# Performance work log

Hardware: AMD Instinct MI355X
Metric: run time of the kernel (lower is better)

## Reference

```python
"""Hybrid decoder trunk: DEPTH post-norm (DeepNorm) layers, each with a parallel head-group
token mixer (multi-head latent attention group + differential attention group) fed by one
combined input projection and merged by concatenation into one output projection, followed by
a channel mixer that alternates dense SwiGLU (even layers) and top-2-of-8 expert SwiGLU (odd layers).

Inputs:  x (BATCH, SEQ, D_MODEL) float32 plus parameters (see setup_inputs).
Output:  (BATCH, SEQ, D_MODEL) float32.
"""
import math
import jax, jax.numpy as jnp
from jax import lax

D_MODEL = 1024
BATCH = 4
SEQ = 4096
DEPTH = 4

MLA_HEADS = 4
MLA_NOPE = 128
MLA_ROPE = 64
MLA_V = 128
MLA_Q_RANK = 384
MLA_KV_RANK = 256
ROPE_THETA = 10000.0
DIFF_HEADS = 4
DIFF_QK = 64
DIFF_V = 2 * DIFF_QK
MIX_WIDTH = MLA_HEADS * MLA_V + DIFF_HEADS * DIFF_V
IN_SIZES = (MLA_Q_RANK, MLA_KV_RANK, MLA_ROPE,
            DIFF_HEADS * 2 * DIFF_QK, DIFF_HEADS * 2 * DIFF_QK, DIFF_HEADS * DIFF_V)
IN_COLS = MLA_Q_RANK + MLA_KV_RANK + MLA_ROPE + 3 * DIFF_HEADS * 2 * DIFF_QK
NUM_BUCKETS = 32
MAX_DISTANCE = 128
D_FF_DENSE = 2816
N_EXPERTS = 8
TOP_K = 2
D_FF_EXPERT = 3584
N_DENSE = (DEPTH + 1) // 2
N_MOE = DEPTH // 2
DN_ALPHA = (2 * DEPTH) ** 0.25
DN_BETA = (8 * DEPTH) ** -0.25
BLOCK_Q = 128


def layer_norm(x, g, b, eps=1e-5):
    xf = x.astype(jnp.float32)
    mu = jnp.mean(xf, -1, keepdims=True)
    var = jnp.mean(jnp.square(xf - mu), -1, keepdims=True)
    return ((xf - mu) * lax.rsqrt(var + eps) * g.astype(jnp.float32) + b.astype(jnp.float32)).astype(x.dtype)


def rms_norm(x, g, eps):
    xf = x.astype(jnp.float32)
    return (xf * lax.rsqrt(jnp.mean(jnp.square(xf), -1, keepdims=True) + eps) * g.astype(jnp.float32)).astype(x.dtype)


def rope_tables(seq):
    pos = jnp.arange(seq, dtype=jnp.float32)
    inv = 1.0 / (ROPE_THETA ** (jnp.arange(0, MLA_ROPE, 2, dtype=jnp.float32) / MLA_ROPE))
    ang = pos[:, None] * inv[None, :]
    return jnp.cos(ang), jnp.sin(ang)


def apply_rope(x, cos, sin):
    xf = x.astype(jnp.float32)
    x1, x2 = jnp.split(xf, 2, axis=-1)
    return jnp.concatenate([x1 * cos - x2 * sin, x2 * cos + x1 * sin], -1).astype(x.dtype)


def t5_causal_bucket(n):
    """n: non-negative int32 distance (query - key) -> bucket in [0, NUM_BUCKETS)."""
    max_exact = NUM_BUCKETS // 2
    nf = jnp.maximum(n, 1).astype(jnp.float32)
    large = max_exact + (jnp.log(nf / max_exact) / math.log(MAX_DISTANCE / max_exact)
                         * (NUM_BUCKETS - max_exact)).astype(jnp.int32)
    large = jnp.minimum(large, NUM_BUCKETS - 1)
    return jnp.where(n < max_exact, n, large)


def _block_positions(q0, seq):
    qpos = q0 + jnp.arange(BLOCK_Q)
    kpos = jnp.arange(seq)
    return qpos, kpos, kpos[None, :] <= qpos[:, None]


def mla_attention(q_nope, q_rope, k_nope, k_rope, v):
    """q_nope (B,S,H,NOPE), q_rope (B,S,H,ROPE), k_nope (B,S,H,NOPE), k_rope (B,S,ROPE), v (B,S,H,V)."""
    b, s, h, dv = v.shape
    scale = (MLA_NOPE + MLA_ROPE) ** -0.5

    def block(q0):
        qn = lax.dynamic_slice_in_dim(q_nope, q0, BLOCK_Q, 1)
        qr = lax.dynamic_slice_in_dim(q_rope, q0, BLOCK_Q, 1)
        logits = (jnp.einsum('bqhd,bkhd->bhqk', qn, k_nope).astype(jnp.float32)
                  + jnp.einsum('bqhd,bkd->bhqk', qr, k_rope).astype(jnp.float32)) * scale
        _, _, mask = _block_positions(q0, s)
        p = jax.nn.softmax(jnp.where(mask, logits, -jnp.inf), axis=-1).astype(v.dtype)
        return jnp.einsum('bhqk,bkhd->bqhd', p, v)

    out = lax.map(block, jnp.arange(s // BLOCK_Q) * BLOCK_Q)
    return jnp.moveaxis(out, 0, 1).reshape(b, s, h, dv)


def diff_attention(q, k, v, bias_dist, lam):
    """q,k (B,S,H,2,QK), v (B,S,H,V), bias_dist (S,H) f32 bias per distance, lam scalar f32."""
    b, s, h, dv = v.shape
    scale = DIFF_QK ** -0.5

    def block(q0):
        qb = lax.dynamic_slice_in_dim(q, q0, BLOCK_Q, 1)
        logits = jnp.einsum('bqhcd,bkhcd->bhcqk', qb, k).astype(jnp.float32) * scale
        qpos, kpos, mask = _block_positions(q0, s)
        rel = jnp.maximum(qpos[:, None] - kpos[None, :], 0)
        bias = jnp.transpose(bias_dist[rel], (2, 0, 1))
        logits = jnp.where(mask, logits + bias[None, :, None], -jnp.inf)
        p = jax.nn.softmax(logits, axis=-1)
        a = (p[:, :, 0] - lam * p[:, :, 1]).astype(v.dtype)
        return jnp.einsum('bhqk,bkhd->bqhd', a, v)

    out = lax.map(block, jnp.arange(s // BLOCK_Q) * BLOCK_Q)
    return jnp.moveaxis(out, 0, 1).reshape(b, s, h, dv)


def hybrid_mixer(x, w_in, q_norm, kv_norm, w_uq, w_uk, w_uv, lam_params, diff_norm, w_o,
                 cos, sin, bias_dist, lambda_init):
    b, s, _ = x.shape
    h = x @ w_in
    splits, acc = [], 0
    for size in IN_SIZES[:-1]:
        acc += size
        splits.append(acc)
    c_q, c_kv, k_r, dq, dk, dv = jnp.split(h, splits, axis=-1)

    q = (rms_norm(c_q, q_norm, 1e-6) @ w_uq).reshape(b, s, MLA_HEADS, MLA_NOPE + MLA_ROPE)
    q_nope = q[..., :MLA_NOPE]
    q_rope = apply_rope(q[..., MLA_NOPE:], cos[None, :, None], sin[None, :, None])
    c_kv = rms_norm(c_kv, kv_norm, 1e-6)
    k_nope = (c_kv @ w_uk).reshape(b, s, MLA_HEADS, MLA_NOPE)
    v_mla = (c_kv @ w_uv).reshape(b, s, MLA_HEADS, MLA_V)
    k_rope = apply_rope(k_r, cos[None], sin[None])
    mla_out = mla_attention(q_nope, q_rope, k_nope, k_rope, v_mla).reshape(b, s, MLA_HEADS * MLA_V)

    lp = lam_params.astype(jnp.float32)
    lam = jnp.exp(jnp.sum(lp[0] * lp[1])) - jnp.exp(jnp.sum(lp[2] * lp[3])) + lambda_init
    dq = dq.reshape(b, s, DIFF_HEADS, 2, DIFF_QK)
    dk = dk.reshape(b, s, DIFF_HEADS, 2, DIFF_QK)
    dv = dv.reshape(b, s, DIFF_HEADS, DIFF_V)
    d_out = diff_attention(dq, dk, dv, bias_dist, lam)
    d_out = rms_norm(d_out, diff_norm, 1e-5) * (1.0 - lambda_init)

    merged = jnp.concatenate([mla_out, d_out.reshape(b, s, DIFF_HEADS * DIFF_V)], axis=-1)
    return merged @ w_o


def swiglu(x, wg, wu, wd):
    return (jax.nn.silu(x @ wg) * (x @ wu)) @ wd


def moe_swiglu(x, router, wg, wu, wd):
    b, s, d = x.shape
    xf = x.reshape(b * s, d)
    logits = (xf @ router).astype(jnp.float32)
    top_v, top_i = lax.top_k(logits, TOP_K)
    gates = jax.nn.softmax(top_v, axis=-1)
    dense_g = jnp.sum(jax.nn.one_hot(top_i, N_EXPERTS, dtype=jnp.float32) * gates[..., None], axis=1).astype(x.dtype)
    y = jnp.zeros_like(xf)
    for e in range(N_EXPERTS):
        y = y + dense_g[:, e:e + 1] * swiglu(xf, wg[e], wu[e], wd[e])
    return y.reshape(b, s, d)


def setup_inputs(seed: int = 0) -> dict:
    key = jax.random.key(seed)
    ks = jax.random.split(key, 24)

    def nrm(k, shape, scale):
        return jax.random.normal(k, shape, jnp.float32) * scale

    col_scale = jnp.concatenate([jnp.ones((IN_COLS - DIFF_HEADS * DIFF_V,), jnp.float32),
                                 jnp.full((DIFF_HEADS * DIFF_V,), DN_BETA, jnp.float32)])
    return {
        "x": nrm(ks[0], (BATCH, SEQ, D_MODEL), 1.0),
        "rel_bias": nrm(ks[1], (NUM_BUCKETS, DIFF_HEADS), 0.5),
        "w_in": nrm(ks[2], (DEPTH, D_MODEL, IN_COLS), D_MODEL ** -0.5) * col_scale,
        "mla_q_norm": 1.0 + nrm(ks[3], (DEPTH, MLA_Q_RANK), 0.02),
        "mla_kv_norm": 1.0 + nrm(ks[4], (DEPTH, MLA_KV_RANK), 0.02),
        "mla_w_uq": nrm(ks[5], (DEPTH, MLA_Q_RANK, MLA_HEADS * (MLA_NOPE + MLA_ROPE)), MLA_Q_RANK ** -0.5),
        "mla_w_uk": nrm(ks[6], (DEPTH, MLA_KV_RANK, MLA_HEADS * MLA_NOPE), MLA_KV_RANK ** -0.5),
        "mla_w_uv": nrm(ks[7], (DEPTH, MLA_KV_RANK, MLA_HEADS * MLA_V), MLA_KV_RANK ** -0.5 * DN_BETA),
        "diff_lambda": nrm(ks[8], (DEPTH, 4, DIFF_QK), 0.1),
        "diff_norm": 1.0 + nrm(ks[9], (DEPTH, DIFF_V), 0.02),
        "w_o": nrm(ks[10], (DEPTH, MIX_WIDTH, D_MODEL), MIX_WIDTH ** -0.5 * DN_BETA),
        "ln1_g": 1.0 + nrm(ks[11], (DEPTH, D_MODEL), 0.02),
        "ln1_b": nrm(ks[12], (DEPTH, D_MODEL), 0.02),
        "ln2_g": 1.0 + nrm(ks[13], (DEPTH, D_MODEL), 0.02),
        "ln2_b": nrm(ks[14], (DEPTH, D_MODEL), 0.02),
        "ffn_w_gate": nrm(ks[15], (N_DENSE, D_MODEL, D_FF_DENSE), D_MODEL ** -0.5 * DN_BETA),
        "ffn_w_up": nrm(ks[16], (N_DENSE, D_MODEL, D_FF_DENSE), D_MODEL ** -0.5 * DN_BETA),
        "ffn_w_down": nrm(ks[17], (N_DENSE, D_FF_DENSE, D_MODEL), D_FF_DENSE ** -0.5 * DN_BETA),
        "moe_router": nrm(ks[18], (N_MOE, D_MODEL, N_EXPERTS), D_MODEL ** -0.5),
        "moe_w_gate": nrm(ks[19], (N_MOE, N_EXPERTS, D_MODEL, D_FF_EXPERT), D_MODEL ** -0.5 * DN_BETA),
        "moe_w_up": nrm(ks[20], (N_MOE, N_EXPERTS, D_MODEL, D_FF_EXPERT), D_MODEL ** -0.5 * DN_BETA),
        "moe_w_down": nrm(ks[21], (N_MOE, N_EXPERTS, D_FF_EXPERT, D_MODEL), D_FF_EXPERT ** -0.5 * DN_BETA),
    }


def reference(x, rel_bias, w_in, mla_q_norm, mla_kv_norm, mla_w_uq, mla_w_uk, mla_w_uv,
              diff_lambda, diff_norm, w_o, ln1_g, ln1_b, ln2_g, ln2_b,
              ffn_w_gate, ffn_w_up, ffn_w_down, moe_router, moe_w_gate, moe_w_up, moe_w_down):
    seq = x.shape[1]
    cos, sin = rope_tables(seq)
    bias_dist = rel_bias.astype(jnp.float32)[t5_causal_bucket(jnp.arange(seq))]
    for l in range(DEPTH):
        lambda_init = 0.8 - 0.6 * math.exp(-0.3 * l)
        mix = hybrid_mixer(x, w_in[l], mla_q_norm[l], mla_kv_norm[l], mla_w_uq[l], mla_w_uk[l],
                           mla_w_uv[l], diff_lambda[l], diff_norm[l], w_o[l],
                           cos, sin, bias_dist, lambda_init)
        x = layer_norm(DN_ALPHA * x + mix, ln1_g[l], ln1_b[l])
        if l % 2 == 0:
            f = swiglu(x, ffn_w_gate[l // 2], ffn_w_up[l // 2], ffn_w_down[l // 2])
        else:
            f = moe_swiglu(x, moe_router[l // 2], moe_w_gate[l // 2], moe_w_up[l // 2], moe_w_down[l // 2])
        x = layer_norm(DN_ALPHA * x + f, ln2_g[l], ln2_b[l])
    return x
```

## Files before the change

### kernel.hip

```cpp
#include <hip/hip_runtime.h>
#include <hip/hip_cooperative_groups.h>
#include <cstdint>
#include <cstdio>
#include <cmath>
namespace cg = cooperative_groups;

#ifndef PIPE_MLA
#define PIPE_MLA true
#endif
#ifndef PIPE_DIFF
#define PIPE_DIFF true
#endif
#ifndef MK_SPLIT
#define MK_SPLIT 0
#endif

#define LAS __attribute__((address_space(3)))
typedef unsigned short bf16_t;
typedef short bf16x8 __attribute__((ext_vector_type(8)));
typedef short s16x4 __attribute__((ext_vector_type(4)));
typedef float f32x2 __attribute__((ext_vector_type(2)));
typedef float f32x4 __attribute__((ext_vector_type(4)));
typedef float f32x16 __attribute__((ext_vector_type(16)));
typedef unsigned u32x2 __attribute__((ext_vector_type(2)));
// ... 664 lines not shown
struct MapWuq { const float* W;
    __device__ __forceinline__ bool contig(int n0) const { return (n0 % 192) < 128; }
    __device__ __forceinline__ void operator()(int n, const float*& src, int& ld, float& sc) const {
        ld = 768; sc = 0.07216878364870323f * LOG2E;
        const int hh = n / 192, j = n % 192; int c = j;
        if (j >= 128) { const int jj = j - 128, i = jj >> 1; c = 128 + ((jj & 1) ? 32 + i : i); }
        src = W + hh * 192 + c; } };
struct MapWukv { const float* Wk; const float* Wv;
    __device__ __forceinline__ bool contig(int) const { return true; }
    __device__ __forceinline__ void operator()(int n, const float*& src, int& ld, float& sc) const { ld = 512; sc = 1.f; src = n < 512 ? Wk + n : Wv + (n - 512); } };
struct MapPlain { const float* W; int N;
    __device__ __forceinline__ bool contig(int) const { return true; }
    __device__ __forceinline__ void operator()(int n, const float*& src, int& ld, float& sc) const { ld = N; sc = 1.f; src = W + n; } };
struct MapGU { const float* Wg; const float* Wu; int F;
    __device__ __forceinline__ bool contig(int) const { return true; }
    __device__ __forceinline__ void operator()(int n, const float*& src, int& ld, float& sc) const { ld = F; sc = 1.f; const int pn = n >> 8, j = n & 255; src = (j < 128) ? Wg + pn * 128 + j : Wu + pn * 128 + (j - 128); } };

__device__ __forceinline__ void cvt_moe(const Args& a, int ml, LAS float* scr, int gw, int NGW, int lane) {
    asm volatile("" : "+v"(lane));
    constexpr int I_GU = (DM / 64) * (2 * FFE / 32), I_D = (FFE / 64) * (DM / 32), I_E = I_GU + I_D;
    const float* wg = gfp(a.in[oi(19)]) + (size_t)ml * NEXP * DM * FFE; const float* wu = gfp(a.in[oi(20)]) + (size_t)ml * NEXP * DM * FFE; const float* wd = gfp(a.in[oi(21)]) + (size_t)ml * NEXP * FFE * DM;
    unsigned char* wsl = opq(a.ws); bf16_t* mgu = (bf16_t*)(wsl + WS_MGU); bf16_t* md = (bf16_t*)(wsl + WS_MD);
    for (int it = gw; it < NEXP * I_E; it += NGW) {
        const int e = it / I_E; int r = it % I_E;
        if (r < I_GU) { MapGU f{wg + (size_t)e * DM * FFE, wu + (size_t)e * DM * FFE, FFE}; cvt_item<MapGU, true>(f, nullptr, DM, (bf16_t*)((unsigned char*)mgu + (size_t)e * 2 * FFE * DM), scr, r, 2 * FFE / 32, lane, W8_GU); }
        else { r -= I_GU; MapPlain f{wd + (size_t)e * FFE * DM, DM}; cvt_item<MapPlain, true>(f, nullptr, FFE, (bf16_t*)((unsigned char*)md + (size_t)e * DM * FFE), scr, r, DM / 32, lane, W8_D); }
    }
}

template <int MODE, bool ROUTE, bool OUT8 = false, bool NOX = false, bool WRY = false>
__device__ __forceinline__ void ln_pass(const Args& a, const ystream_t* Ysrc, const float* Xres, const float* g, const float* b, float* Xout, bf16_t* XB,
                                        const float* router, unsigned* cnt, int gw, int NGW, int lane, LAS unsigned char* lds_, const float* g1 = nullptr, const float* b1 = nullptr, int stslot = 20) {
    asm volatile("" : "+v"(lane));
    unsigned char* wsl = opq(a.ws);
    const bf16_t* oslot = (const bf16_t*)(wsl + WS_OSLOT); const bf16_t* oslot2 = (const bf16_t*)(wsl + WS_OSLOT2);
    f32x4* route = (f32x4*)(wsl + WS_ROUTE);
    const int* slots = (const int*)(wsl + WS_ROUTE + 512 * 1024);
    float* st = (float*)(wsl + WS_SS);
    unsigned long long pk = 0ull;
#pragma unroll 2
    for (int m = gw; m < M; m += NGW) {
        f32x4 v[4];
        if constexpr (MODE == 0) {
#pragma unroll
            for (int j = 0; j < 4; ++j) v[j] = ld4h(Ysrc + (size_t)m * DM + (lane + 64 * j) * 4);
        } else {
            const f32x4 rt = route[m]; const int s1 = slots[2 * m], s2 = slots[2 * m + 1];
            const float mu1 = st[(size_t)m * 32 + 20], rs1 = st[(size_t)m * 32 + 21];
#pragma unroll
            for (int j = 0; j < 4; ++j) { const f32x4 yv1 = ld4h(Ysrc + (size_t)m * DM + (lane + 64 * j) * 4);
                const f32x4 xv = (yv1 - mu1) * rs1 * *((const f32x4*)g1 + lane + 64 * j) + *((const f32x4*)b1 + lane + 64 * j);
                const unsigned o1 = *((const unsigned*)((const unsigned char*)oslot + (size_t)s1 * DM) + lane + 64 * j), o2 = *((const unsigned*)((const unsigned char*)oslot + (size_t)s2 * DM) + lane + 64 * j);
                const unsigned p1 = *((const unsigned*)((const unsigned char*)oslot2 + (size_t)s1 * DM) + lane + 64 * j), p2 = *((const unsigned*)((const unsigned char*)oslot2 + (size_t)s2 * DM) + lane + 64 * j);
                const f32x2 a1l = __builtin_amdgcn_cvt_pk_f32_fp8((int)o1, false), a1h = __builtin_amdgcn_cvt_pk_f32_fp8((int)o1, true), b1l = __builtin_amdgcn_cvt_pk_f32_fp8((int)p1, false), b1h = __builtin_amdgcn_cvt_pk_f32_fp8((int)p1, true);
                const f32x2 a2l = __builtin_amdgcn_cvt_pk_f32_fp8((int)o2, false), a2h = __builtin_amdgcn_cvt_pk_f32_fp8((int)o2, true), b2l = __builtin_amdgcn_cvt_pk_f32_fp8((int)p2, false), b2h = __builtin_amdgcn_cvt_pk_f32_fp8((int)p2, true);
                const float g1s = rt[2] * (1.0f / O8), g2s = rt[3] * (1.0f / O8);
                f32x4 r;
                r[0] = xv[0] * DN_ALPHA + g1s * (a1l.x + b1l.x) + g2s * (a2l.x + b2l.x);
                r[1] = xv[1] * DN_ALPHA + g1s * (a1l.y + b1l.y) + g2s * (a2l.y + b2l.y);
                r[2] = xv[2] * DN_ALPHA + g1s * (a1h.x + b1h.x) + g2s * (a2h.x + b2h.x);
                r[3] = xv[3] * DN_ALPHA + g1s * (a1h.y + b1h.y) + g2s * (a2h.y + b2h.y);
                if constexpr (WRY) st4h((ystream_t*)Ysrc + (size_t)m * DM + (lane + 64 * j) * 4, r);
                v[j] = r; }
        }
        float s = 0.f;
#pragma unroll
        for (int j = 0; j < 4; ++j) s += (v[j][0] + v[j][1]) + (v[j][2] + v[j][3]);
        const float mean = wave_sum(s) * (1.f / DM); float s2 = 0.f;
#pragma unroll
        for (int j = 0; j < 4; ++j) { v[j] = v[j] - mean; s2 += (v[j][0] * v[j][0] + v[j][1] * v[j][1]) + (v[j][2] * v[j][2] + v[j][3] * v[j][3]); }
        const float rstd = __builtin_amdgcn_rsqf(wave_sum(s2) * (1.f / DM) + 1e-5f);
#pragma unroll
        for (int j = 0; j < 4; ++j) { const f32x4 gv = *((const f32x4*)g + lane + 64 * j), bv = *((const f32x4*)b + lane + 64 * j);
            v[j] = v[j] * rstd * gv + bv;
            if constexpr (!NOX) *((f32x4*)(Xout + (size_t)m * DM) + lane + 64 * j) = v[j];
            if constexpr (OUT8) { *((unsigned*)((unsigned char*)XB + (size_t)m * DM) + lane + 64 * j) = cvt4_fp8(v[j][0], v[j][1], v[j][2], v[j][3]); }
            else if (XB) { u32x2 w; w.x = cvt_pk_bf16(v[j][0], v[j][1]); w.y = cvt_pk_bf16(v[j][2], v[j][3]); *((u32x2*)(XB + (size_t)m * DM) + lane + 64 * j) = w; } }
        if constexpr (NOX) { if (lane == 0) { st[(size_t)m * 32 + stslot] = mean; st[(size_t)m * 32 + stslot + 1] = rstd; } }
        if constexpr (ROUTE) {
            float lg[8];
#pragma unroll
            for (int e = 0; e < 8; ++e) lg[e] = 0.f;
#pragma unroll
            for (int j = 0; j < 4; ++j)
#pragma unroll
                for (int q = 0; q < 4; ++q) { const int k = (lane + 64 * j) * 4 + q; const f32x4 r0 = *(const f32x4*)(router + (size_t)k * 8), r1 = *(const f32x4*)(router + (size_t)k * 8 + 4); const float xv = v[j][q];
                    lg[0] += xv * r0[0]; lg[1] += xv * r0[1]; lg[2] += xv * r0[2]; lg[3] += xv * r0[3]; lg[4] += xv * r1[0]; lg[5] += xv * r1[1]; lg[6] += xv * r1[2]; lg[7] += xv * r1[3]; }
#pragma unroll
            for (int e = 0; e < 8; ++e) lg[e] = wave_sum(lg[e]);
            int e1 = 0; float v1 = lg[0];
#pragma unroll
            for (int e = 1; e < 8; ++e) if (lg[e] > v1) { v1 = lg[e]; e1 = e; }
            int e2 = -1; float v2 = -__builtin_inff();
#pragma unroll
            for (int e = 0; e < 8; ++e) if (e != e1 && lg[e] > v2) { v2 = lg[e]; e2 = e; }
            const float g2 = 1.0f / (1.0f + __expf(v1 - v2)), g1 = 1.0f - g2;
            if (lane == 0) { f32x4 rt; rt[0] = __int_as_float(e1); rt[1] = __int_as_float(e2); rt[2] = g1; rt[3] = g2; route[m] = rt; }
            pk += (1ull << (8 * e1)) + (1ull << (8 * e2));
        }
    }
    if constexpr (ROUTE) {
        LAS unsigned* lc = (LAS unsigned*)(lds_ + 131072);
        const bool w0 = (gw & 7) == 0;
        if (w0 && lane < 8) lc[lane] = 0u;
        __syncthreads();
        if (lane < 8) atomicAdd((unsigned*)(lc + lane), (unsigned)((pk >> (8 * lane)) & 255ull));
        __syncthreads();
        if (w0 && lane < 8) atomicAdd(cnt + lane, lc[lane]);
    }
}

#define XB_TMO      128
#define XB_XCNT(j)  (256  + 64 * (j))
#define XB_XSUB(j)  (1280 + 64 * (j))
#define XB_XGEN(j)  (2304 + 64 * (j))
#define XB_TOP      3328
#define XB_TOPGEN   3392
#define XCD_BAR_WORDS 3456
#define XB_SPIN_CAP (1u << 22)
__device__ __forceinline__ unsigned xb_ld(unsigned* p)              { return __hip_atomic_load(p, __ATOMIC_RELAXED, __HIP_MEMORY_SCOPE_AGENT); }
__device__ __forceinline__ unsigned xb_add(unsigned* p, unsigned v) { return __hip_atomic_fetch_add(p, v, __ATOMIC_RELAXED, __HIP_MEMORY_SCOPE_AGENT); }
__device__ __forceinline__ unsigned xb_xcc_id() { return (unsigned)__builtin_amdgcn_s_getreg((3 << 11) | 20) & 0xFu; }
#define XB_SPIN(cond, bar) do { unsigned _sp = 0; while (cond) { __builtin_amdgcn_s_sleep(1); \
    if ((++_sp & 255u) == 0u) { if (xb_ld(&(bar)[XB_TMO])) break; if (_sp > XB_SPIN_CAP) { atomicAdd(&(bar)[XB_TMO], 1u); break; } } } } while (0)
struct XcdBarrier { unsigned* bar; unsigned x; volatile LAS unsigned* st; };
__device__ __forceinline__ XcdBarrier xcd_barrier_post(unsigned* bar, volatile LAS unsigned* st) {
    XcdBarrier b; b.bar = bar; b.x = xb_xcc_id(); b.st = st;
    if (threadIdx.x == 0) (void)xb_add(&bar[XB_XCNT(b.x)], 1u);
    return b;
}
__device__ __forceinline__ void xcd_barrier_complete(unsigned* bar, unsigned x, unsigned& nloc, unsigned& nx) {
    const unsigned G = gridDim.x * gridDim.y * gridDim.z;
    unsigned sum, cnt, mine, sp = 0u;
    for (;;) {
        sum = 0u; cnt = 0u; mine = 0u;
#pragma unroll
        for (unsigned j = 0; j < 16; ++j) { const unsigned c = xb_ld(&bar[XB_XCNT(j)]); sum += c; cnt += (c > 0u) ? 1u : 0u; mine = (j == x) ? c : mine; }
        if (sum == G) break;
        __builtin_amdgcn_s_sleep(1);
        if ((++sp & 255u) == 0u) { if (xb_ld(&bar[XB_TMO])) break; if (sp > XB_SPIN_CAP) { atomicAdd(&bar[XB_TMO], 1u); break; } }
    }
    nloc = mine > 0u ? mine : 1u; nx = cnt > 0u ? cnt : 1u;
}
__device__ __forceinline__ void xcd_barrier(const XcdBarrier& b) {
    asm volatile("s_waitcnt vmcnt(0)" ::: "memory");
    __syncthreads();
    if (threadIdx.x == 0) {
        unsigned* bar = b.bar;
        __builtin_amdgcn_s_waitcnt(0);
        unsigned nloc = b.st[0], nx = b.st[1];
        if (nloc == 0u) { xcd_barrier_complete(bar, b.x, nloc, nx); b.st[0] = nloc; b.st[1] = nx; }
        const unsigned old = xb_add(&bar[XB_XSUB(b.x)], 1u);
        const unsigned gen = old / nloc;
        if (old + 1u == (gen + 1u) * nloc) {
            __builtin_amdgcn_fence(__ATOMIC_RELEASE, "agent");
            asm volatile("s_waitcnt vmcnt(0)" ::: "memory");
            const unsigned og = xb_add(&bar[XB_TOP], 1u);
            const unsigned tg = og / nx;
            if (og + 1u == (tg + 1u) * nx) xb_add(&bar[XB_TOPGEN], 1u);
            else XB_SPIN(xb_ld(&bar[XB_TOPGEN]) == tg, bar);
            __builtin_amdgcn_fence(__ATOMIC_ACQUIRE, "agent");
            xb_add(&bar[XB_XGEN(b.x)], 1u);
            asm volatile("s_waitcnt vmcnt(0)" ::: "memory");
        } else {
            XB_SPIN(xb_ld(&bar[XB_XGEN(b.x)]) == gen, bar);
            __builtin_amdgcn_fence(__ATOMIC_ACQUIRE, "agent");
            asm volatile("s_waitcnt vmcnt(0)" ::: "memory");
        }
    }
    __syncthreads();
}
constexpr int CW_BAR = 16384;

__global__ void __launch_bounds__(512, 2) mega_fwd(Args a) {
    extern __shared__ __attribute__((aligned(16))) unsigned char lds_raw[];
    LAS unsigned char* lds = (LAS unsigned char*)lds_raw;
    cg::grid_group grid = cg::this_grid();
    const int tid = threadIdx.x, wave = __builtin_amdgcn_readfirstlane(tid >> 6);
#define FRESH_LANE(name) int name = threadIdx.x; asm volatile("" : "+v"(name)); name &= 63
    const int G = gridDim.x, bx = blockIdx.x;
    const int vcu = (G % 8 == 0) ? (bx % 8) * (G / 8) + bx / 8 : bx;
    const int gw = vcu * 8 + wave, NGW = G * 8;
#define ws opq(a.ws)
#define ctl ((unsigned*)(ws + WS_CTL))
#define tab ((float*)(ws + WS_TAB))
#define ssq ((float*)(ws + WS_SS))
#define sskv ((float*)(ws + WS_SS))
#define WinT ((bf16_t*)(ws + WS_WIN))
#define WuqT ((bf16_t*)(ws + WS_WUQ))
#define WukvT ((bf16_t*)(ws + WS_WUKV))
#define WoT ((bf16_t*)(ws + WS_WO))
#define WguT ((bf16_t*)(ws + WS_WGU))
#define WdT ((bf16_t*)(ws + WS_WD))
#define MguT ((bf16_t*)(ws + WS_MGU))
#define MdT ((bf16_t*)(ws + WS_MD))
#define Xf ((float*)(ws + WS_X))
#define XB ((bf16_t*)(ws + WS_XB))
#define Y ((ystream_t*)(ws + WS_Y))
#define Hb ((bf16_t*)(ws + WS_H))
#define QMb ((bf16_t*)(ws + WS_QM))
#define KVb ((bf16_t*)(ws + WS_KVB))
#define MRG ((bf16_t*)(ws + WS_MRG))
#define O0buf ((float*)(ws + WS_O0))
#define O1buf ((float*)(ws + WS_O0 + 32 * MiB))
#define ACT ((bf16_t*)(ws + WS_ACT))
#define XG ((bf16_t*)(ws + WS_XG))
#define MACT ((bf16_t*)(ws + WS_MACT))
#define OSLOT ((bf16_t*)(ws + WS_OSLOT))
    LAS float* scr = (LAS float*)(lds + wave * 16384);

    volatile LAS unsigned* bst = (volatile LAS unsigned*)(lds + LDS_BYTES - 64);
    if (tid < 2) bst[tid] = 0u;
    __syncthreads();
    XcdBarrier xbar = xcd_barrier_post((unsigned*)(ws + WS_CTL) + CW_BAR, bst);
    int ph = 0;
    const int lo = a.ph_lo, hi = a.ph_hi;
#ifndef EN
#define EN 0xFFFFF
#endif
#ifndef REP
#define REP 0
#endif
#define PH_BEGIN(k) if (lo <= ph && ph < hi) { if constexpr ((EN >> (k)) & 1) for (int rep_ = 0; rep_ < ((((REP) >> (k)) & 1) ? 2 : 1); ++rep_) {
#define PH_END() } if (ph + 1 < hi) { if (ph == 0) grid.sync(); else xcd_barrier(xbar); } } ++ph;

    PH_BEGIN(0)
    {
        FRESH_LANE(lane_);
#define lane lane_
        constexpr int I_IN = (DM / 64) * (HC / 32), I_UQ = (384 / 64) * (768 / 32), I_UKV = (256 / 64) * (1024 / 32), I_O = (DM / 64) * (DM / 32), I_L = I_IN + I_UQ + I_UKV + I_O;
        constexpr int I_GU = (DM / 64) * (2 * FFD / 32), I_D = (FFD / 64) * (DM / 32), I_F = I_GU + I_D;
        for (int it = gw; it < 4 * I_L + 2 * I_F; it += NGW) {
            if (it < 4 * I_L) { const int l = it / I_L; int r = it % I_L;
                if (r < I_IN) { MapWin f{gfp(a.in[oi(2)]) + (size_t)l * DM * 2240}; cvt_item(f, nullptr, DM, WinT + (size_t)l * HC * DM, scr, r, HC / 32, lane); continue; } r -= I_IN;
                if (r < I_UQ) { MapWuq f{gfp(a.in[oi(5)]) + (size_t)l * 384 * 768}; cvt_item(f, gfp(a.in[oi(3)]) + l * 384, 384, WuqT + (size_t)l * 768 * 384, scr, r, 768 / 32, lane); continue; } r -= I_UQ;
                if (r < I_UKV) { MapWukv f{gfp(a.in[oi(6)]) + (size_t)l * 256 * 512, gfp(a.in[oi(7)]) + (size_t)l * 256 * 512}; cvt_item(f, gfp(a.in[oi(4)]) + l * 256, 256, WukvT + (size_t)l * 1024 * 256, scr, r, 1024 / 32, lane); continue; } r -= I_UKV;
                { MapPlain f{gfp(a.in[oi(10)]) + (size_t)l * DM * DM, DM}; cvt_item(f, nullptr, DM, WoT + (size_t)l * DM * DM, scr, r, DM / 32, lane); }
            } else { const int q = it - 4 * I_L, d = q / I_F; int r = q % I_F;
                if (r < I_GU) { MapGU f{gfp(a.in[oi(15)]) + (size_t)d * DM * FFD, gfp(a.in[oi(16)]) + (size_t)d * DM * FFD, FFD}; cvt_item<MapGU, true>(f, nullptr, DM, (bf16_t*)((unsigned char*)WguT + (size_t)d * 2 * FFD * DM), scr, r, 2 * FFD / 32, lane, W8_GU); }
                else { r -= I_GU; MapPlain f{gfp(a.in[oi(17)]) + (size_t)d * FFD * DM, DM}; cvt_item<MapPlain, true>(f, nullptr, FFD, (bf16_t*)((unsigned char*)WdT + (size_t)d * DM * FFD), scr, r, DM / 32, lane, W8_D); }
            }
        }
        cvt_moe(a, 0, scr, gw, NGW, fresh_lane());
        for (int m = gw; m < M; m += NGW) {
#pragma unroll
            for (int j = 0; j < 4; ++j) { const f32x4 v = *((const f32x4*)(gfp(a.in[oi(0)]) + (size_t)m * DM) + lane + 64 * j); u32x2 w; w.x = cvt_pk_bf16(v[0], v[1]); w.y = cvt_pk_bf16(v[2], v[3]); *((u32x2*)(XB + (size_t)m * DM) + lane + 64 * j) = w; }
        }
        for (int i = bx * 512 + tid; i < SEQ * 32; i += G * 512) { const int pos = i >> 5, fi = i & 31; const float ang = (float)pos * a.inv[fi];
            const double rev = (double)ang * 0.15915494309189535; const float fr = (float)(rev - __builtin_rint(rev));
            tab[2 * i] = __builtin_amdgcn_cosf(fr); tab[2 * i + 1] = __builtin_amdgcn_sinf(fr); }
        if (bx == 0 && tid < 128) ctl[tid] = 0u;
#undef lane
    }
    PH_END()

    for (int l = 0; l < DEPTH; ++l) {
        const bool moe = (l & 1) != 0; const int li = l >> 1;
        const float* xres = (l == 0) ? gfp(a.in[oi(0)]) : Xf;
#define splitA (G == 256)
        PH_BEGIN(1)
        { pg8::StaticOrder S; S.init(M, splitA ? 2048 : HC, G, obx()); pg8::EpiH E{Hb, ssq, sskv, tab};
          pg8::gemm_phase(lds, XB, DM, WinT + (size_t)l * HC * DM, DM, DM, S, E); }
        PH_END()
        PH_BEGIN(2)
        {
#ifndef NOQ
          if (splitA && bx >= 192) { pg8::OneUnit S{obx() - 192, 8, true}; pg8::EpiH E{Hb, ssq, sskv, tab};
            pg8::gemm_phase(lds, XB, DM, WinT + (size_t)l * HC * DM, DM, DM, S, E); }
          else { pg8::StaticOrder S; S.init(M, QMC, splitA ? 192 : G, obx()); pg8::EpiQ E{QMb, ssq, tab};
            pg8::gemm_phase(lds, Hb + C_CQ, HC, WuqT + (size_t)l * 768 * 384, 384, 384, S, E); }
#endif
#ifndef NOKV
          { pg8::StaticOrder S; S.init(M, KVC, G, obx()); pg8::EpiKV E{KVb, sskv};
            pg8::gemm_phase(lds, Hb + C_CKV, HC, WukvT + (size_t)l * 1024 * 256, 256, 256, S, E); }
#endif
        }
        PH_END()
        PH_BEGIN(3)
        {
            unsigned* qc = ctl + 512 + l;
            volatile LAS int* qslot = (volatile LAS int*)(lds + LDS_BYTES - 32);
            for (;;) {
                if (tid == 0) *qslot = (int)atomicAdd(qc, 1u);
                __syncthreads();
                const int it = __builtin_amdgcn_readfirstlane(*qslot);
                __syncthreads();
                if (it >= 768) break;
                int acc = 0, ent = 0, r = 0;
                for (int e = 0; e < 32; ++e) { const int en = (int)a.aq[e]; const int n = (en >> 8) ? 32 : 16; if (it >= acc && it < acc + n) { ent = en; r = it - acc; } acc += n; }
                const int qb = ent & 255; const bool is_diff = (ent >> 8) != 0;
                const int bh = is_diff ? (r >> 1) : r, c = r & 1, b = bh >> 2, hh = bh & 3;
                const size_t rb = (size_t)b * SEQ;
                if (!is_diff) {
                    att::AttnArgs A; A.Q = QMb + rb * QMC + hh * 192; A.K = KVb + rb * KVC + hh * 128; A.K2 = Hb + rb * HC + C_KR;
                    A.V = KVb + rb * KVC + 512 + hh * 128; A.P0 = qb * 256; A.Out = MRG + rb * 1024 + hh * 128; A.O0 = nullptr;
                    att::attn_block<true, 0, PIPE_MLA>(A, (char*)lds_raw);
                } else {
                    if (tid < 128) { const float* rbias = gfp(a.in[oi(1)]); ((float*)(lds_raw + att::LDS_BIAS))[tid] = (rbias[a.bucket[tid] * 4 + hh] - rbias[31 * 4 + hh]) * LOG2E; }
                    __syncthreads();
                    att::AttnArgs A; A.K = nullptr; A.V = Hb + rb * HC + C_DV + hh * 128; A.P0 = qb * 256; A.Out = nullptr;
                    A.O0 = (float*)((bf16_t*)(c ? O1buf : O0buf) + rb * 512 + hh * 128);
                    A.Q = Hb + rb * HC + C_DQ + hh * 128 + c * 64; A.K2 = Hb + rb * HC + C_DK + hh * 128 + c * 64;
                    att::attn_block<false, 1, PIPE_DIFF>(A, (char*)lds_raw);
                }
            }
        }
        PH_END()
        PH_BEGIN(13)
        {
            FRESH_LANE(lane_);
#define lane lane_
            const float* lp = gfp(a.in[oi(8)]) + (size_t)l * 256;
            const float s1 = wave_sum(lp[lane] * lp[64 + lane]), s2 = wave_sum(lp[128 + lane] * lp[192 + lane]);
            const float lam = __expf(s1) - __expf(s2) + a.lam_init[oi(l)];
            const float osc = 1.0f - a.lam_init[oi(l)];
            const float* dn = gfp(a.in[oi(9)]) + l * 128 + (lane & 15) * 8;
            const f32x4 g0 = *(const f32x4*)dn * osc, g1 = *(const f32x4*)(dn + 4) * osc;
            for (int m = gw; m < M; m += NGW) {
                const u32x4 q0 = *(const u32x4*)((const bf16_t*)O0buf + (size_t)m * 512 + lane * 8), q1 = *(const u32x4*)((const bf16_t*)O1buf + (size_t)m * 512 + lane * 8);
#define BLO(w) __uint_as_float((w) << 16)
#define BHI(w) __uint_as_float((w) & 0xffff0000u)
                const f32x4 d0 = (f32x4){BLO(q0.x), BHI(q0.x), BLO(q0.y), BHI(q0.y)} - (f32x4){BLO(q1.x), BHI(q1.x), BLO(q1.y), BHI(q1.y)} * lam;
                const f32x4 d1 = (f32x4){BLO(q0.z), BHI(q0.z), BLO(q0.w), BHI(q0.w)} - (f32x4){BLO(q1.z), BHI(q1.z), BLO(q1.w), BHI(q1.w)} * lam;
#undef BLO
#undef BHI
                float ss = (d0[0] * d0[0] + d0[1] * d0[1]) + (d0[2] * d0[2] + d0[3] * d0[3]) + (d1[0] * d1[0] + d1[1] * d1[1]) + (d1[2] * d1[2] + d1[3] * d1[3]);
                ss += __shfl_xor(ss, 1); ss += __shfl_xor(ss, 2); ss += __shfl_xor(ss, 4); ss += __shfl_xor(ss, 8);
                const float rs = __builtin_amdgcn_rsqf(ss * (1.0f / 128.0f) + 1e-5f);
                pg8::store8(MRG + (size_t)m * 1024 + 512 + lane * 8, d0 * rs * g0, d1 * rs * g1);
            }
#undef lane
        }
        PH_END()
        PH_BEGIN(4)
        { pg8::StaticOrder S; S.init(M, DM, G, obx());
          if (l == 0) { pg8::EpiY E{xres, Y, 1.0f}; pg8::gemm_phase(lds, MRG, DM, WoT + (size_t)l * DM * DM, DM, DM, S, E); }
          else { pg8::EpiYLN E{Y, ssq, gfp(a.in[oi(13)]) + (l - 1) * DM, gfp(a.in[oi(14)]) + (l - 1) * DM, 1.0f, 22};
                 pg8::gemm_phase(lds, MRG, DM, WoT + (size_t)l * DM * DM, DM, DM, S, E); } }
        PH_END()
        PH_BEGIN(5)
        { if (moe) ln_pass<0, true, true, true>(a, Y, nullptr, gfp(a.in[oi(11)]) + l * DM, gfp(a.in[oi(12)]) + l * DM, Xf, (bf16_t*)(ws + WS_XB8), gfp(a.in[oi(18)]) + (size_t)li * DM * 8, ctl + CW_CNT + 8 * li, gw, NGW, fresh_lane(), lds);
          else ln_pass<0, false, true, true>(a, Y, nullptr, gfp(a.in[oi(11)]) + l * DM, gfp(a.in[oi(12)]) + l * DM, Xf, (bf16_t*)(ws + WS_XB8), nullptr, nullptr, gw, NGW, fresh_lane(), lds);
          if (l == 2) cvt_moe(a, 1, scr, gw, NGW, fresh_lane()); }
        PH_END()
        if (!moe) {
            PH_BEGIN(6)
            { pg8::StaticOrder S; S.init(M, 2 * FFD, G, obx()); pg8::EpiSwiGLU8 E{(unsigned char*)ACT, FFD};
              pg8::gemm_phase<pg8::EpiSwiGLU8, pg8::StaticOrder, true>(lds, (const bf16_t*)(ws + WS_XB8), DM / 2, (const bf16_t*)((unsigned char*)WguT + (size_t)li * 2 * FFD * DM), DM / 2, DM / 2, S, E); }
            PH_END()
            PH_BEGIN(7)
            { pg8::StaticOrder S; S.init(M, DM, G, obx()); pg8::EpiYLN E{Y, ssq, gfp(a.in[oi(11)]) + l * DM, gfp(a.in[oi(12)]) + l * DM, 1.0f / (W8_D * A8_ACT), 20};
              pg8::gemm_phase<pg8::EpiYLN, pg8::StaticOrder, true>(lds, ACT, FFD / 2, (const bf16_t*)((unsigned char*)WdT + (size_t)li * DM * FFD), FFD / 2, FFD / 2, S, E); }
            PH_END()
            PH_BEGIN(8)
            { ln_pass<0, false, false, true>(a, Y, nullptr, gfp(a.in[oi(13)]) + l * DM, gfp(a.in[oi(14)]) + l * DM, nullptr, XB, nullptr, nullptr, gw, NGW, fresh_lane(), lds, nullptr, nullptr, 22); }
            PH_END()
        } else {
            unsigned* cnt = ctl + CW_CNT + 8 * li; unsigned* cur = ctl + CW_CUR + 8 * li;
            PH_BEGIN(9)
            {
                FRESH_LANE(lane_);
#define lane lane_
                int rbase[8]; { int acc = 0;
#pragma unroll
                    for (int e = 0; e < 8; ++e) { rbase[e] = acc * 256; acc += (__builtin_amdgcn_readfirstlane((int)__hip_atomic_load(cnt + e, __ATOMIC_RELAXED, __HIP_MEMORY_SCOPE_AGENT)) + 255) >> 8; } }
                const f32x4* route = (const f32x4*)(ws + WS_ROUTE); int* slots = (int*)(ws + WS_ROUTE + 512 * 1024);
                LAS unsigned* lc = (LAS unsigned*)(lds + 131072);
                unsigned long long pk = 0ull;
                for (int m = gw; m < M; m += NGW) { const f32x4 rt = route[m]; pk += (1ull << (8 * __float_as_int(rt[0]))) + (1ull << (8 * __float_as_int(rt[1]))); }
                if (lane < 8) lc[wave * 8 + lane] = (unsigned)((pk >> (8 * lane)) & 255ull);
                __syncthreads();
                if (wave == 0 && lane < 8) {
                    unsigned tot = 0u, pre[8];
#pragma unroll
                    for (int w = 0; w < 8; ++w) { pre[w] = tot; tot += lc[w * 8 + lane]; }
                    int rb = 0;
#pragma unroll
                    for (int e = 0; e < 8; ++e) if (e == lane) rb = rbase[e];
                    const unsigned base = atomicAdd(cur + lane, tot) + (unsigned)rb;
#pragma unroll
                    for (int w = 0; w < 8; ++w) lc[64 + w * 8 + lane] = base + pre[w];
                }
                __syncthreads();
                unsigned nb[8];
#pragma unroll
                for (int e = 0; e < 8; ++e) nb[e] = lc[64 + wave * 8 + e];
                for (int m = gw; m < M; m += NGW) {
                    const f32x4 rt = route[m]; const int e1 = __float_as_int(rt[0]), e2 = __float_as_int(rt[1]);
                    int s1 = 0, s2 = 0;
#pragma unroll
                    for (int e = 0; e < 8; ++e) { if (e == e1) { s1 = (int)nb[e]; nb[e]++; } if (e == e2) { s2 = (int)nb[e]; nb[e]++; } }
                    const u32x4 q = *((const u32x4*)((const unsigned char*)(ws + WS_XB8) + (size_t)m * DM) + lane);
                    *((u32x4*)((unsigned char*)XG + (size_t)s1 * DM) + lane) = q; *((u32x4*)((unsigned char*)XG + (size_t)s2 * DM) + lane) = q;
                    if (lane == 0) { slots[2 * m] = s1; slots[2 * m + 1] = s2; }
                }
#undef lane
            }
            PH_END()
            pg8::MoeOrder MO; { int t[8], tot = 0;
#pragma unroll
                for (int e = 0; e < 8; ++e) { t[e] = (__builtin_amdgcn_readfirstlane((int)__hip_atomic_load(cnt + e, __ATOMIC_RELAXED, __HIP_MEMORY_SCOPE_AGENT)) + 255) >> 8; tot += t[e]; }
                MO.t0 = t[0]; MO.t1 = t[1]; MO.t2 = t[2]; MO.t3 = t[3]; MO.t4 = t[4]; MO.t5 = t[5]; MO.t6 = t[6]; MO.t7 = t[7]; MO.G = G; MO.c = bx; MO.NT = 0; MO.total = tot; MO.ks = 1; MO.kh = 0; }
            PH_BEGIN(10)
            { pg8::MoeOrder S = MO; S.NT = 2 * FFE / 256; S.total = MO.total * S.NT; pg8::EpiSwiGLU8 E{(unsigned char*)MACT, FFE};
              pg8::gemm_phase<pg8::EpiSwiGLU8, pg8::MoeOrder, true>(lds, XG, DM / 2, MguT, DM / 2, DM / 2, S, E); }
            PH_END()
            PH_BEGIN(11)
            { pg8::MoeOrder S = MO; S.NT = DM / 256; S.ks = 2; S.kh = FFE / 4; S.total = MO.total * S.NT * 2; pg8::EpiF8 E{(unsigned char*)OSLOT, DM, (size_t)(WS_OSLOT2 - WS_OSLOT), O8 / (W8_D * A8_ACT)};
              pg8::gemm_phase<pg8::EpiF8, pg8::MoeOrder, true>(lds, MACT, FFE / 2, MdT, FFE / 2, FFE / 4, S, E); }
            PH_END()
            PH_BEGIN(12)
            { if (l == DEPTH - 1) ln_pass<1, false>(a, Y, nullptr, gfp(a.in[oi(13)]) + l * DM, gfp(a.in[oi(14)]) + l * DM, a.out + oz(), nullptr, nullptr, nullptr, gw, NGW, fresh_lane(), lds, gfp(a.in[oi(11)]) + l * DM, gfp(a.in[oi(12)]) + l * DM);
              else ln_pass<1, false, false, true, true>(a, Y, nullptr, gfp(a.in[oi(13)]) + l * DM, gfp(a.in[oi(14)]) + l * DM, nullptr, XB, nullptr, nullptr, gw, NGW, fresh_lane(), lds, gfp(a.in[oi(11)]) + l * DM, gfp(a.in[oi(12)]) + l * DM, 22); }
            PH_END()
        }
    }
#undef PH_BEGIN
#undef PH_END
}
#undef ws
#undef ctl
#undef tab
#undef ssq
#undef sskv
#undef Y
#undef XB
#undef Xf
constexpr int N_PHASES = 1 + 2 * 9 + 2 * 10;

extern "C" void kernel_launch(void* const* d_in, const int* in_sizes, int n_in, void* d_out, int out_size, void* d_ws, size_t ws_size, hipStream_t stream) {
    static int grid = 0;
    if (grid == 0) {
        if (n_in != 22 || in_sizes[0] != M * DM || out_size != M * DM || ws_size < WS_END) { fprintf(stderr, "kernel_launch: unexpected shapes (n_in %d, ws %zu)\n", n_in, ws_size); grid = -1; return; }
        int dev = 0, cus = 0, per_cu = 0;
        (void)hipGetDevice(&dev); (void)hipDeviceGetAttribute(&cus, hipDeviceAttributeMultiprocessorCount, dev);
        if (hipFuncSetAttribute((const void*)mega_fwd, hipFuncAttributeMaxDynamicSharedMemorySize, LDS_BYTES) != hipSuccess) { fprintf(stderr, "kernel_launch: hipFuncSetAttribute failed\n"); grid = -1; return; }
        if (hipOccupancyMaxActiveBlocksPerMultiprocessor(&per_cu, (const void*)mega_fwd, 512, LDS_BYTES) != hipSuccess || per_cu < 1) { fprintf(stderr, "kernel_launch: occupancy query says %d\n", per_cu); per_cu = 1; }
        (void)hipGetLastError();
        grid = cus * 1;
        if (grid <= 0) grid = 256;
    }
    if (grid < 0) return;
    (void)hipMemsetAsync((char*)d_ws + WS_CTL, 0, 1 * MiB, stream);
    Args a{};
    for (int i = 0; i < 22; ++i) a.in[i] = (const float*)d_in[i];
    a.out = (float*)d_out; a.ws = (unsigned char*)d_ws;
    for (int i = 0; i < 32; ++i) a.inv[i] = 1.0f / powf(10000.0f, (float)(2 * i) / 64.0f);
    for (int l = 0; l < 4; ++l) a.lam_init[l] = (float)(0.8 - 0.6 * exp(-0.3 * (double)l));
    for (int n = 0; n < 128; ++n) { int bkt;
        if (n < 16) bkt = n; else { const float nf = (float)n; const float v = logf(nf / 16.0f) / (float)log(8.0) * 16.0f; bkt = 16 + (int)v; if (bkt > 31) bkt = 31; }
        a.bucket[n] = (unsigned char)bkt; }
    {
        int di = 15, mi = 15;
        for (int e = 0; e < 32; ++e) { const float dc = di >= 0 ? 4.0f * (di + 1) : -1.f, mc = mi >= 0 ? 2.8f * (mi + 1) : -1.f;
            if (dc >= mc) { a.aq[e] = (unsigned short)((1 << 8) | di); --di; } else { a.aq[e] = (unsigned short)mi; --mi; } }
    }
#if MK_SPLIT
    for (int p = 0; p < N_PHASES; ++p) { a.ph_lo = p; a.ph_hi = p + 1; hipLaunchKernelGGL(mega_fwd, dim3(grid), dim3(512), LDS_BYTES, stream, a); }
#else
    a.ph_lo = 0; a.ph_hi = N_PHASES;
    void* args[] = {&a};
    hipError_t e = hipLaunchCooperativeKernel((const void*)mega_fwd, dim3(grid), dim3(512), args, LDS_BYTES, stream);
    if (e != hipSuccess) fprintf(stderr, "cooperative launch failed: %s (grid %d)\n", hipGetErrorString(e), grid);
#endif
}
```

Measured before the change: 3.691 ms.

## Fuse differential-attention combine and RMS norm into attention phase via completion counters

Removes the separate phase 13 that combined the two differential-attention halves (O0 - lambda*O1), RMS-normalized them and wrote them into the merge buffer. Each diff attention block now increments a per-(layer, head, query-block) atomic counter after its output is visible. The block that arrives second performs the combine and norm for that 256-row tile. This drops one grid-wide barrier per layer and overlaps the combine with ongoing attention work. The cost is extra fences, atomics and block syncs inside the attention loop, plus a dependence on correct memory ordering between the two halves.

```diff
diff --git a/kernel.hip b/kernel.hip
--- a/kernel.hip
+++ b/kernel.hip
@@ -990,34 +990,42 @@
                     A.O0 = (float*)((bf16_t*)(c ? O1buf : O0buf) + rb * 512 + hh * 128);
                     A.Q = Hb + rb * HC + C_DQ + hh * 128 + c * 64; A.K2 = Hb + rb * HC + C_DK + hh * 128 + c * 64;
                     att::attn_block<false, 1, PIPE_DIFF>(A, (char*)lds_raw);
+                    asm volatile("s_waitcnt vmcnt(0)" ::: "memory");
+                    __syncthreads();
+                    if (tid == 0) {
+                        __builtin_amdgcn_fence(__ATOMIC_RELEASE, "agent"); asm volatile("s_waitcnt vmcnt(0)" ::: "memory");
+                        const unsigned old_ = __hip_atomic_fetch_add(ctl + 1024 + l * 256 + bh * 16 + qb, 1u, __ATOMIC_RELAXED, __HIP_MEMORY_SCOPE_AGENT);
+                        if (old_ == 1u) { __builtin_amdgcn_fence(__ATOMIC_ACQUIRE, "agent"); asm volatile("s_waitcnt vmcnt(0)" ::: "memory"); }
+                        *qslot = (int)old_;
+                    }
+                    __syncthreads();
+                    const int second = __builtin_amdgcn_readfirstlane(*qslot);
+                    __syncthreads();
+                    if (second == 1) {
+                        FRESH_LANE(ln_);
+                        const float* lp = gfp(a.in[oi(8)]) + (size_t)l * 256;
+                        const float s1 = wave_sum(lp[ln_] * lp[64 + ln_]), s2 = wave_sum(lp[128 + ln_] * lp[192 + ln_]);
+                        const float lam = __expf(s1) - __expf(s2) + a.lam_init[oi(l)];
+                        const float osc = 1.0f - a.lam_init[oi(l)];
+                        const float* dn = gfp(a.in[oi(9)]) + l * 128 + (ln_ & 15) * 8;
+                        const f32x4 g0 = *(const f32x4*)dn * osc, g1 = *(const f32x4*)(dn + 4) * osc;
+                        const size_t row0 = rb + (size_t)qb * 256 + wave * 32 + (ln_ >> 4);
+#pragma unroll 2
+                        for (int i = 0; i < 8; ++i) { const size_t m = row0 + 4 * i;
+                            const u32x4 q0 = *(const u32x4*)((const bf16_t*)O0buf + m * 512 + hh * 128 + (ln_ & 15) * 8), q1 = *(const u32x4*)((const bf16_t*)O1buf + m * 512 + hh * 128 + (ln_ & 15) * 8);
+#define BLO(w) __uint_as_float((w) << 16)
+#define BHI(w) __uint_as_float((w) & 0xffff0000u)
+                            const f32x4 d0 = (f32x4){BLO(q0.x), BHI(q0.x), BLO(q0.y), BHI(q0.y)} - (f32x4){BLO(q1.x), BHI(q1.x), BLO(q1.y), BHI(q1.y)} * lam;
+                            const f32x4 d1 = (f32x4){BLO(q0.z), BHI(q0.z), BLO(q0.w), BHI(q0.w)} - (f32x4){BLO(q1.z), BHI(q1.z), BLO(q1.w), BHI(q1.w)} * lam;
+#undef BLO
+#undef BHI
+                            float ss = (d0[0] * d0[0] + d0[1] * d0[1]) + (d0[2] * d0[2] + d0[3] * d0[3]) + (d1[0] * d1[0] + d1[1] * d1[1]) + (d1[2] * d1[2] + d1[3] * d1[3]);
+                            ss += __shfl_xor(ss, 1); ss += __shfl_xor(ss, 2); ss += __shfl_xor(ss, 4); ss += __shfl_xor(ss, 8);
+                            const float rs = __builtin_amdgcn_rsqf(ss * (1.0f / 128.0f) + 1e-5f);
+                            pg8::store8(MRG + m * 1024 + 512 + hh * 128 + (ln_ & 15) * 8, d0 * rs * g0, d1 * rs * g1); }
+                    }
                 }
             }
-        }
-        PH_END()
-        PH_BEGIN(13)
-        {
-            FRESH_LANE(lane_);
-#define lane lane_
-            const float* lp = gfp(a.in[oi(8)]) + (size_t)l * 256;
-            const float s1 = wave_sum(lp[lane] * lp[64 + lane]), s2 = wave_sum(lp[128 + lane] * lp[192 + lane]);
-            const float lam = __expf(s1) - __expf(s2) + a.lam_init[oi(l)];
-            const float osc = 1.0f - a.lam_init[oi(l)];
-            const float* dn = gfp(a.in[oi(9)]) + l * 128 + (lane & 15) * 8;
-            const f32x4 g0 = *(const f32x4*)dn * osc, g1 = *(const f32x4*)(dn + 4) * osc;
-            for (int m = gw; m < M; m += NGW) {
-                const u32x4 q0 = *(const u32x4*)((const bf16_t*)O0buf + (size_t)m * 512 + lane * 8), q1 = *(const u32x4*)((const bf16_t*)O1buf + (size_t)m * 512 + lane * 8);
-#define BLO(w) __uint_as_float((w) << 16)
-#define BHI(w) __uint_as_float((w) & 0xffff0000u)
-                const f32x4 d0 = (f32x4){BLO(q0.x), BHI(q0.x), BLO(q0.y), BHI(q0.y)} - (f32x4){BLO(q1.x), BHI(q1.x), BLO(q1.y), BHI(q1.y)} * lam;
-                const f32x4 d1 = (f32x4){BLO(q0.z), BHI(q0.z), BLO(q0.w), BHI(q0.w)} - (f32x4){BLO(q1.z), BHI(q1.z), BLO(q1.w), BHI(q1.w)} * lam;
-#undef BLO
-#undef BHI
-                float ss = (d0[0] * d0[0] + d0[1] * d0[1]) + (d0[2] * d0[2] + d0[3] * d0[3]) + (d1[0] * d1[0] + d1[1] * d1[1]) + (d1[2] * d1[2] + d1[3] * d1[3]);
-                ss += __shfl_xor(ss, 1); ss += __shfl_xor(ss, 2); ss += __shfl_xor(ss, 4); ss += __shfl_xor(ss, 8);
-                const float rs = __builtin_amdgcn_rsqf(ss * (1.0f / 128.0f) + 1e-5f);
-                pg8::store8(MRG + (size_t)m * 1024 + 512 + lane * 8, d0 * rs * g0, d1 * rs * g1);
-            }
-#undef lane
         }
         PH_END()
         PH_BEGIN(4)
@@ -1114,7 +1122,7 @@
 #undef Y
 #undef XB
 #undef Xf
-constexpr int N_PHASES = 1 + 2 * 9 + 2 * 10;
+constexpr int N_PHASES = 1 + 2 * 8 + 2 * 9;
 
 extern "C" void kernel_launch(void* const* d_in, const int* in_sizes, int n_in, void* d_out, int out_size, void* d_ws, size_t ws_size, hipStream_t stream) {
     static int grid = 0;
```

Result: no change. 3.686 ms (-0.1%).
